# Performance work log

Measured on AMD Instinct MI355X. Metric: run time of the kernel, lower is better.

The kernel has to match this reference:

```python
import math
import jax, jax.numpy as jnp
from jax import lax
import numpy as np

D_MODEL = 1024
BATCH = 8
SEQ = 4096
DEPTH = 1
DEC_BATCH = 128
DEC_SEQ = 1
PAST_LEN = 16384

ATT_HEADS = 8
ATT_KV_HEADS = 2
ATT_GROUP = ATT_HEADS // ATT_KV_HEADS
HEAD_DIM = 64
WINDOW = 128
ATT_BLOCK = WINDOW
ROPE_DIMS = HEAD_DIM // 4
ROPE_THETA = 500000.0
RET_HEADS = 4
RET_DK = 128
RET_DV = 128
RET_CHUNK = 128
RET_THETA = 10000.0
ATT_WIDTH = ATT_HEADS * HEAD_DIM
KV_WIDTH = ATT_KV_HEADS * HEAD_DIM
RET_QK_WIDTH = RET_HEADS * RET_DK
RET_WIDTH = RET_HEADS * RET_DV
MIX_WIDTH = ATT_WIDTH + RET_WIDTH
IN_SPLITS = (ATT_WIDTH, KV_WIDTH, KV_WIDTH, RET_QK_WIDTH, RET_QK_WIDTH, RET_WIDTH, RET_WIDTH)
IN_WIDTH = sum(IN_SPLITS)
D_FF = -(-8 * D_MODEL // (3 * 256)) * 256
DEEPNORM_ALPHA = (2 * DEPTH) ** 0.25
DEEPNORM_BETA = (8 * DEPTH) ** -0.25
LN_EPS = 1e-5
GN_EPS = 1e-6


def layer_norm(x, w, b):
    xf = x.astype(jnp.float32)
    mu = jnp.mean(xf, -1, keepdims=True)
    var = jnp.mean(jnp.square(xf - mu), -1, keepdims=True)
    return ((xf - mu) * lax.rsqrt(var + LN_EPS) * w.astype(jnp.float32) + b.astype(jnp.float32)).astype(x.dtype)


def rope(x, pos, n_rot, theta):
    half = n_rot // 2
    inv = theta ** (-jnp.arange(half, dtype=jnp.float32) / half)
    ang = pos.astype(jnp.float32)[:, None] * inv[None, :]
    cos = jnp.cos(ang)[:, None, :]
    sin = jnp.sin(ang)[:, None, :]
    xf = x.astype(jnp.float32)
    x1 = xf[..., :half]
    x2 = xf[..., half:n_rot]
    out = jnp.concatenate([x1 * cos - x2 * sin, x2 * cos + x1 * sin, xf[..., n_rot:]], -1)
    return out.astype(x.dtype)


def ada_mod(c, w_ada, b_ada):
    m = jax.nn.silu(c) @ w_ada + b_ada
    shift, scale, gate = jnp.split(m, 3, axis=-1)
    return shift[:, None, :], scale[:, None, :], gate[:, None, :]


def project_in(h, w_in):
    z = h @ w_in
    return jnp.split(z, np.cumsum(IN_SPLITS)[:-1].tolist(), axis=-1)


def attend(q, k, v, qpos, kpos, sinks):
    s = jnp.einsum('bnqhgd,bnkhd->bnhgqk', q, k).astype(jnp.float32) * (HEAD_DIM ** -0.5)
    dist = qpos[:, :, None] - kpos[:, None, :]
    mask = (dist >= 0) & (dist <= WINDOW) & (kpos[:, None, :] >= 0)
    s = jnp.where(mask[None, :, None, None], s, -jnp.inf)
    sink = sinks.astype(jnp.float32).reshape(ATT_KV_HEADS, ATT_GROUP)[None, None, :, :, None, None]
    m = jnp.maximum(jnp.max(s, -1, keepdims=True), sink)
    p = jnp.exp(s - m)
    w = p / (jnp.sum(p, -1, keepdims=True) + jnp.exp(sink - m))
    o = jnp.einsum('bnhgqk,bnkhd->bnqhgd', w.astype(v.dtype), v)
    B, N, Lq = o.shape[:3]
    return o.reshape(B, N * Lq, ATT_WIDTH)


def retention_log_decay():
    return jnp.log1p(-jnp.exp(jnp.linspace(math.log(1.0 / 32), math.log(1.0 / 512), RET_HEADS))).astype(jnp.float32)


def retention_chunk(S, q, k, v, log_gamma):
    q = q.astype(jnp.float32)
    k = k.astype(jnp.float32)
    v = v.astype(jnp.float32)
    Sf = S.astype(jnp.float32)
    L = q.shape[1]
    idx = jnp.arange(L, dtype=jnp.float32)
    diff = idx[:, None] - idx[None, :]
    decay = jnp.where(diff[None] >= 0, jnp.exp(log_gamma[:, None, None] * jnp.maximum(diff, 0.0)[None]), 0.0)
    scores = jnp.einsum('bihd,bjhd->bhij', q, k) * decay[None]
    o = jnp.einsum('bhij,bjhe->bihe', scores, v)
    q_dec = q * jnp.exp(log_gamma[None, :] * (idx[:, None] + 1.0))[None, :, :, None]
    o = o + jnp.einsum('bihd,bhde->bihe', q_dec, Sf)
    k_dec = k * jnp.exp(log_gamma[None, :] * (L - 1.0 - idx[:, None]))[None, :, :, None]
    S_new = jnp.exp(log_gamma * L)[None, :, None, None] * Sf + jnp.einsum('bjhd,bjhe->bhde', k_dec, v)
    return S_new.astype(S.dtype), o


def retention_output(o, g, gn_w):
    mu = jnp.mean(o, -1, keepdims=True)
    var = jnp.mean(jnp.square(o - mu), -1, keepdims=True)
    n = ((o - mu) * lax.rsqrt(var + GN_EPS)).reshape(o.shape[0], o.shape[1], RET_WIDTH)
    n = n * gn_w.astype(jnp.float32)
    return (jax.nn.silu(g.astype(jnp.float32)) * n).astype(g.dtype)


def split_heads(q, k, v, rq, rk, rv, pos):
    B, L, _ = q.shape
    q = rope(q.reshape(B, L, ATT_HEADS, HEAD_DIM), pos, ROPE_DIMS, ROPE_THETA)
    k = rope(k.reshape(B, L, ATT_KV_HEADS, HEAD_DIM), pos, ROPE_DIMS, ROPE_THETA)
    v = v.reshape(B, L, ATT_KV_HEADS, HEAD_DIM)
    rq = rope(rq.reshape(B, L, RET_HEADS, RET_DK), pos, RET_DK, RET_THETA)
    rk = rope(rk.reshape(B, L, RET_HEADS, RET_DK), pos, RET_DK, RET_THETA) * (RET_DK ** -0.5)
    rv = rv.reshape(B, L, RET_HEADS, RET_DV)
    return q, k, v, rq, rk, rv


def mixer_prompt(h, w_in, sinks, gn_w, w_out):
    B, S, _ = h.shape
    q, k, v, rq, rk, rv, rg = project_in(h, w_in)
    pos = jnp.arange(S, dtype=jnp.int32)
    q, k, v, rq, rk, rv = split_heads(q, k, v, rq, rk, rv, pos)
    nb = S // ATT_BLOCK
    qb = q.reshape(B, nb, ATT_BLOCK, ATT_KV_HEADS, ATT_GROUP, HEAD_DIM)
    kb = k.reshape(B, nb, ATT_BLOCK, ATT_KV_HEADS, HEAD_DIM)
    vb = v.reshape(B, nb, ATT_BLOCK, ATT_KV_HEADS, HEAD_DIM)
    pad = ((0, 0), (1, 0), (0, 0), (0, 0), (0, 0))
    k_band = jnp.concatenate([jnp.pad(kb, pad)[:, :-1], kb], axis=2)
    v_band = jnp.concatenate([jnp.pad(vb, pad)[:, :-1], vb], axis=2)
    qpos = pos.reshape(nb, ATT_BLOCK)
    kpos = (jnp.arange(nb, dtype=jnp.int32)[:, None] - 1) * ATT_BLOCK + jnp.arange(2 * ATT_BLOCK, dtype=jnp.int32)[None, :]
    att = attend(qb, k_band, v_band, qpos, kpos, sinks)
    nc = S // RET_CHUNK
    to_chunks = lambda t: jnp.moveaxis(t.reshape(B, nc, RET_CHUNK, RET_HEADS, t.shape[-1]), 1, 0)
    log_gamma = retention_log_decay()
    S0 = jnp.zeros((B, RET_HEADS, RET_DK, RET_DV), jnp.float32)
    S_fin, o = lax.scan(lambda st, xs: retention_chunk(st, xs[0], xs[1], xs[2], log_gamma), S0,
                        (to_chunks(rq), to_chunks(rk), to_chunks(rv)))
    o = jnp.moveaxis(o, 0, 1).reshape(B, S, RET_HEADS, RET_DV)
    ret = retention_output(o, rg, gn_w)
    y = jnp.concatenate([att, ret], -1) @ w_out
    return y, k[:, S - WINDOW:], v[:, S - WINDOW:], S_fin


def mixer_sample(h, cache_k, cache_v, state, w_in, sinks, gn_w, w_out):
    B, L, _ = h.shape
    q, k, v, rq, rk, rv, rg = project_in(h, w_in)
    pos = PAST_LEN + jnp.arange(L, dtype=jnp.int32)
    q, k, v, rq, rk, rv = split_heads(q, k, v, rq, rk, rv, pos)
    k_all = jnp.concatenate([cache_k.astype(k.dtype), k], axis=1)
    v_all = jnp.concatenate([cache_v.astype(v.dtype), v], axis=1)
    kpos = PAST_LEN - WINDOW + jnp.arange(WINDOW + L, dtype=jnp.int32)
    att = attend(q.reshape(B, 1, L, ATT_KV_HEADS, ATT_GROUP, HEAD_DIM), k_all[:, None], v_all[:, None],
                 pos[None], kpos[None], sinks)
    S_new, o = retention_chunk(state, rq, rk, rv, retention_log_decay())
    ret = retention_output(o, rg, gn_w)
    y = jnp.concatenate([att, ret], -1) @ w_out
    return y, k_all[:, L:], v_all[:, L:], S_new


def swiglu(h, w_up, w_down):
    g, u = jnp.split(h @ w_up, 2, axis=-1)
    return (jax.nn.silu(g) * u) @ w_down


def setup_inputs(seed: int = 0) -> dict:
    key = jax.random.key(seed)
    ks = jax.random.split(key, 24)
    nrm = lambda k, shape, s: jax.random.normal(k, shape, jnp.float32) * s
    D = D_MODEL
    return {
        'x_prompt': nrm(ks[0], (BATCH, SEQ, D), 1.0),
        'x_sample': nrm(ks[1], (DEC_BATCH, DEC_SEQ, D), 1.0),
        'c_prompt': nrm(ks[2], (BATCH, D), 1.0),
        'c_sample': nrm(ks[3], (DEC_BATCH, D), 1.0),
        'cache_k': nrm(ks[4], (DEPTH, DEC_BATCH, WINDOW, ATT_KV_HEADS, HEAD_DIM), 1.0),
        'cache_v': nrm(ks[5], (DEPTH, DEC_BATCH, WINDOW, ATT_KV_HEADS, HEAD_DIM), 1.0),
        'state_ret': nrm(ks[6], (DEPTH, DEC_BATCH, RET_HEADS, RET_DK, RET_DV), 0.5),
        'w_ada_mix': nrm(ks[7], (DEPTH, D, 3 * D), 0.1 * D ** -0.5),
        'b_ada_mix': nrm(ks[8], (DEPTH, 3 * D), 0.01),
        'w_in': nrm(ks[9], (DEPTH, D, IN_WIDTH), D ** -0.5),
        'att_sinks': nrm(ks[10], (DEPTH, ATT_HEADS), 1.0),
        'ret_gn_w': 1.0 + nrm(ks[11], (DEPTH, RET_WIDTH), 0.01),
        'w_out': nrm(ks[12], (DEPTH, MIX_WIDTH, D), DEEPNORM_BETA * MIX_WIDTH ** -0.5),
        'ln1_w': 1.0 + nrm(ks[13], (DEPTH, D), 0.01),
        'ln1_b': nrm(ks[14], (DEPTH, D), 0.01),
        'w_ada_ffn': nrm(ks[15], (DEPTH, D, 3 * D), 0.1 * D ** -0.5),
        'b_ada_ffn': nrm(ks[16], (DEPTH, 3 * D), 0.01),
        'w_up': nrm(ks[17], (DEPTH, D, 2 * D_FF), D ** -0.5),
        'w_down': nrm(ks[18], (DEPTH, D_FF, D), DEEPNORM_BETA * D_FF ** -0.5),
        'ln2_w': 1.0 + nrm(ks[19], (DEPTH, D), 0.01),
        'ln2_b': nrm(ks[20], (DEPTH, D), 0.01),
    }


def reference(x_prompt, x_sample, c_prompt, c_sample, cache_k, cache_v, state_ret,
              w_ada_mix, b_ada_mix, w_in, att_sinks, ret_gn_w, w_out, ln1_w, ln1_b,
              w_ada_ffn, b_ada_ffn, w_up, w_down, ln2_w, ln2_b):
    yp, ys = x_prompt, x_sample
    kp_l, vp_l, sp_l, ks_l, vs_l, ss_l = [], [], [], [], [], []
    for l in range(DEPTH):
        shp, scp, gtp = ada_mod(c_prompt, w_ada_mix[l], b_ada_mix[l])
        shs, scs, gts = ada_mod(c_sample, w_ada_mix[l], b_ada_mix[l])
        mp, kp, vp, sp = mixer_prompt(yp * (1.0 + scp) + shp, w_in[l], att_sinks[l], ret_gn_w[l], w_out[l])
        ms, ks, vs, ss = mixer_sample(ys * (1.0 + scs) + shs, cache_k[l], cache_v[l], state_ret[l],
                                      w_in[l], att_sinks[l], ret_gn_w[l], w_out[l])
        yp = layer_norm(DEEPNORM_ALPHA * yp + (1.0 + gtp) * mp, ln1_w[l], ln1_b[l])
        ys = layer_norm(DEEPNORM_ALPHA * ys + (1.0 + gts) * ms, ln1_w[l], ln1_b[l])
        shp, scp, gtp = ada_mod(c_prompt, w_ada_ffn[l], b_ada_ffn[l])
        shs, scs, gts = ada_mod(c_sample, w_ada_ffn[l], b_ada_ffn[l])
        fp = swiglu(yp * (1.0 + scp) + shp, w_up[l], w_down[l])
        fs = swiglu(ys * (1.0 + scs) + shs, w_up[l], w_down[l])
        yp = layer_norm(DEEPNORM_ALPHA * yp + (1.0 + gtp) * fp, ln2_w[l], ln2_b[l])
        ys = layer_norm(DEEPNORM_ALPHA * ys + (1.0 + gts) * fs, ln2_w[l], ln2_b[l])
        kp_l.append(kp); vp_l.append(vp); sp_l.append(sp)
        ks_l.append(ks); vs_l.append(vs); ss_l.append(ss)
    new_k_prompt = jnp.stack(kp_l, 0)
    new_v_prompt = jnp.stack(vp_l, 0)
    new_ret_prompt = jnp.stack(sp_l, 0)
    new_k_sample = jnp.stack(ks_l, 0)
    new_v_sample = jnp.stack(vs_l, 0)
    new_ret_sample = jnp.stack(ss_l, 0)
    return (yp, ys, new_k_prompt, new_v_prompt, new_ret_prompt, new_k_sample, new_v_sample, new_ret_sample)
```

## Files before the change

kernel.hip:

```cpp
#include <hip/hip_runtime.h>
#include <hip/hip_cooperative_groups.h>
#include <cstdio>
namespace cg = cooperative_groups;

#define LAS __attribute__((address_space(3)))
typedef unsigned short bf16_t;
typedef short bf16x8 __attribute__((ext_vector_type(8)));
typedef float f32x4 __attribute__((ext_vector_type(4)));
typedef unsigned u32x4 __attribute__((ext_vector_type(4)));
typedef unsigned u32x2 __attribute__((ext_vector_type(2)));

constexpr int DM = 1024, SEQ = 4096, NBATCH = 8, TP = NBATCH * SEQ  , NS = 128, TV = TP + NS  , TPAD = TP + 256  ;
constexpr int INW = 2816, DFF = 2816, PAST = 16384;
constexpr float ALPHA = 1.189207115002721f;
constexpr float RK_SCALE = 0.08838834764831845f;
constexpr size_t O_YP = 0, O_YS = (size_t)TP * DM, O_KP = O_YS + (size_t)NS * DM, O_VP = O_KP + 131072, O_RP = O_VP + 131072,
                 O_KS = O_RP + 524288, O_VS = O_KS + 2097152, O_RS = O_VS + 2097152;
constexpr size_t al256(size_t x) { return (x + 255) & ~(size_t)255; }
constexpr size_t WS_WIN = 0;
constexpr size_t WS_WOUT = WS_WIN + (size_t)INW * DM * 2;
constexpr size_t WS_WUP = WS_WOUT + (size_t)DM * DM * 2;
constexpr size_t WS_WDOWN = WS_WUP + (size_t)2 * DFF * DM * 2;
constexpr size_t WS_WADA = WS_WDOWN + (size_t)DM * DFF * 2;
constexpr size_t WS_SC = WS_WADA + (size_t)6144 * DM * 2;
constexpr size_t WS_MOD = WS_SC + (size_t)256 * DM * 2;
constexpr size_t WS_ROPEA = WS_MOD + (size_t)256 * 6144 * 4;
constexpr size_t WS_ROPER = al256(WS_ROPEA + (size_t)4097 * 16 * 4);
constexpr size_t WS_STAT1 = al256(WS_ROPER + (size_t)4097 * 128 * 4);
constexpr size_t WS_STAT2 = WS_STAT1 + (size_t)TPAD * 2 * 4;
constexpr size_t WS_H = al256(WS_STAT2 + (size_t)TPAD * 2 * 4);
constexpr size_t WS_Z = WS_H + (size_t)TPAD * DM * 2;
constexpr size_t WS_MIX = WS_Z + (size_t)TPAD * INW * 2;
constexpr size_t WS_SST = WS_MIX + (size_t)TPAD * DM * 2;
constexpr size_t WS_BAR = WS_SST + (size_t)1024 * 16384 * 2;
constexpr size_t WS_CNT = WS_BAR + 16384;
constexpr size_t WS_END = WS_CNT + 528 * 64;

struct Params {
    const float *x_prompt, *x_sample, *c_prompt, *c_sample, *cache_k, *cache_v, *state_ret, *w_ada_mix, *b_ada_mix, *w_in, *att_sinks, *ret_gn_w, *w_out,
        *ln1_w, *ln1_b, *w_ada_ffn, *b_ada_ffn, *w_up, *w_down, *ln2_w, *ln2_b;
    float* out; unsigned char* ws;
};

__device__ __forceinline__ unsigned cvt_pk_bf16(float lo, float hi) { unsigned r; asm volatile("v_cvt_pk_bf16_f32 %0, %1, %2" : "=v"(r) : "v"(lo), "v"(hi)); return r; }
__device__ __forceinline__ float bf2f(bf16_t b) { return __uint_as_float(((unsigned)b) << 16); }
__device__ __forceinline__ bf16_t f2bf(float f) { return (bf16_t)(cvt_pk_bf16(f, 0.f) & 0xffffu); }
__device__ __forceinline__ float bflo(unsigned u) { return __uint_as_float(u << 16); }
__device__ __forceinline__ float bfhi(unsigned u) { return __uint_as_float(u & 0xffff0000u); }
__device__ __forceinline__ float silu_f(float v) { return v / (1.f + __expf(-v)); }
__device__ __forceinline__ float log_gamma(int h) {
    return h == 0 ? -0.0317486983145803f : (h == 1 ? -0.012479111952334388f : (h == 2 ? -0.004933717393740471f : -0.0019550348358033506f));
}
__device__ __forceinline__ int att_dim(int p) { if (p >= 16) return p; const int g = p >> 3, j = p & 7; return j < 4 ? 4 * g + j : 8 + 4 * g + (j - 4); }
__device__ __forceinline__ int ret_dim(int p) { const int g = p >> 3, j = p & 7; return j < 4 ? 4 * g + j : 64 + 4 * g + (j - 4); }
__device__ __forceinline__ int in_col(int P) {
    if (P < 640) return (P & ~63) + att_dim(P & 63);
    if (P >= 768 && P < 1792) { const int p = (P - 768) & 127; return P - p + ret_dim(p); }
    return P;
}
__device__ __forceinline__ int up_col(int P) { const int pn = P >> 8, q = P & 255; return q < 128 ? pn * 128 + q : DFF + pn * 128 + (q - 128); }

namespace pg8 {
constexpr int BM = 256, BK = 64, HALF = 128, HTB = HALF * BK * 2, STAGE_BYTES = 8 * HTB, NXCD = 8, WGM = 8;
__device__ __forceinline__ int lds_byte(int r, int c) { const int st = (r >> 4) * 2 + (c >> 5), rr = r & 15, cc = c & 31, ob = rr * 64 + cc * 2; return st * 1024 + (ob ^ (((ob >> 9) & 1) << 5)); }
__device__ __forceinline__ void stage_rc(int b, int& R, int& C) { const int st = b / 1024, sb = b % 1024, swz = sb ^ (((sb >> 9) & 1) << 5); R = (st >> 1) * 16 + swz / 64; C = (st & 1) * 32 + (swz % 64) / 2; }
__device__ __forceinline__ int perm32(int rho) { const int n = rho >> 4, i = rho & 15; return 8 * (i >> 2) + 4 * n + (i & 3); }
struct Unit { int pm, pn; };
struct Gemm { const bf16_t* A; const bf16_t* Bt; int M, N, K; };
struct StaticOrder {
    int nM, nN, nwg, G, c;
    __device__ void init(int M, int N, int G_, int c_) { nM = M / BM; nN = N / BM; nwg = nM * nN; G = G_; c = c_; }
    __device__ bool next(int i, Unit& u) const {
        const long L = (long)i * G + c; if (L >= nwg) return false;
        int wgid = (int)L; { const int q = nwg / NXCD, r = nwg % NXCD, xcd = wgid % NXCD, off = wgid / NXCD; wgid = (xcd < r ? xcd * (q + 1) : r * (q + 1) + (xcd - r) * q) + off; }
        const int nig = WGM * nN, gid = wgid / nig, fm = gid * WGM, gsz = (nM - fm) < WGM ? (nM - fm) : WGM;
        u.pm = fm + ((wgid % nig) % gsz); u.pn = (wgid % nig) / gsz; return true;
    }
};

template <class Epi, class Sched>
__device__ __forceinline__ void gemm_phase(LAS unsigned char* lds, const Gemm g, const Sched& S, const Epi& E) {
    const int tid = threadIdx.x, wid = __builtin_amdgcn_readfirstlane(tid >> 6), lane = tid & 63, wr = wid >> 2, wc = wid & 3, fr = lane & 15, fq = lane >> 4;
    const int K = g.K, nt = K / BK;
    unsigned voffA[2], voffB[2];
#pragma unroll
    for (int i = 0; i < 2; ++i) { int R, C; stage_rc(tid * 16 + i * 8192, R, C); const int Rb = Epi::PERM ? ((R & ~31) + perm32(R & 31)) : R;
        voffA[i] = (unsigned)(R * K + C) * 2u; voffB[i] = (unsigned)(Rb * K + C) * 2u; }
    const size_t kstep = (size_t)(BK * 2);
    const size_t hstep = (size_t)HALF * K * 2;
    const size_t tstep = 2 * hstep;
    const unsigned ldsw = (unsigned)wid * 1024u;
    const int aoff = lds_byte(wr * 64 + fr, fq * 8), boff = lds_byte(wc * 32 + fr, fq * 8);
#define PG8_SA(b, h) (((b) * 2 + (h)) * HTB)
#define PG8_SB(b, h) ((4 + (b) * 2 + (h)) * HTB)
#define PG8_STAGE(bufoff, gbase, voff) do { _Pragma("unroll") for (int _i = 0; _i < 2; ++_i) \
        __builtin_amdgcn_global_load_lds((const unsigned*)((const char*)(gbase) + (voff)[_i]), (LAS unsigned*)(lds + (bufoff) + ldsw + _i * 8192), 16, 0, 0); } while (0)
#define PG8_LDA(dst, b, h) do { _Pragma("unroll") for (int m = 0; m < 4; ++m) _Pragma("unroll") for (int k = 0; k < 2; ++k) dst[m][k] = *(const LAS bf16x8*)(lds + PG8_SA(b, h) + aoff + m * 2048 + k * 1024); } while (0)
#define PG8_LDB(dst, b, h) do { _Pragma("unroll") for (int n = 0; n < 2; ++n) _Pragma("unroll") for (int k = 0; k < 2; ++k) dst[n][k] = *(const LAS bf16x8*)(lds + PG8_SB(b, h) + boff + n * 2048 + k * 1024); } while (0)
#define PG8_MMA(ai, bj, At, Bt) do { __builtin_amdgcn_s_setprio(1); _Pragma("unroll") for (int m = 0; m < 4; ++m) _Pragma("unroll") for (int n = 0; n < 2; ++n) _Pragma("unroll") for (int k = 0; k < 2; ++k) \
        acc[ai][bj][m][n] = __builtin_amdgcn_mfma_f32_16x16x32_bf16(Bt[n][k], At[m][k], acc[ai][bj][m][n], 0, 0, 0); __builtin_amdgcn_s_setprio(0); } while (0)
#define PG8_WAIT_V(n) asm volatile("s_waitcnt vmcnt(" #n ")" ::: "memory")
#define PG8_WAIT_L(n) asm volatile("s_waitcnt lgkmcnt(" #n ")" ::: "memory")
// ... 48 lines not shown
#pragma unroll
        for (int a = 0; a < 2; ++a)
#pragma unroll
            for (int b = 0; b < 2; ++b)
#pragma unroll
                for (int m = 0; m < 4; ++m)
#pragma unroll
                    for (int n = 0; n < 2; ++n) acc[a][b][m][n] = (f32x4){0.f, 0.f, 0.f, 0.f};
        cur = nxt; cA = nA; cB = nB; ++ui;
        if constexpr (Epi::ALIGNED) { if (wr == 1) PG8_BAR; }
    }
    PG8_WAIT_V(0);
    if constexpr (!Epi::ALIGNED) { if (wr == 0) PG8_BAR; }
    PG8_BAR;
#undef PG8_SA
#undef PG8_SB
#undef PG8_STAGE
#undef PG8_LDA
#undef PG8_LDB
#undef PG8_MMA
#undef PG8_WAIT_V
#undef PG8_WAIT_L
#undef PG8_BAR
#undef PG8_SCHED
}
}
using pg8::Unit;

struct EpiAda {
    static constexpr bool PERM = false, ALIGNED = false;
    float* mod; const float* b_mix; const float* b_ffn;
    __device__ __forceinline__ void operator()(const f32x4 (&acc)[2][2][4][2], const Unit& u, int wr, int wc, int fr, int fq) const {
#pragma unroll
        for (int ai = 0; ai < 2; ++ai)
#pragma unroll
            for (int m = 0; m < 4; ++m) {
                const int r = u.pm * 256 + ai * 128 + wr * 64 + m * 16 + fr;
#pragma unroll
                for (int bj = 0; bj < 2; ++bj)
#pragma unroll
                    for (int n = 0; n < 2; ++n) {
                        const int c = u.pn * 256 + bj * 128 + wc * 32 + n * 16 + fq * 4;
                        const f32x4 bv = c < 3072 ? *(const f32x4*)(b_mix + c) : *(const f32x4*)(b_ffn + c - 3072);
                        *(f32x4*)(mod + (size_t)r * 6144 + c) = acc[ai][bj][m][n] + bv;
                    }
            }
    }
};

struct EpiIn {
    static constexpr bool PERM = true, ALIGNED = true;
    bf16_t* Z; const float* ropeA; const float* ropeR; float* out;
    __device__ __forceinline__ void operator()(const f32x4 (&acc)[2][2][4][2], const Unit& u, int wr, int wc, int fr, int fq) const {
#pragma unroll
        for (int bj = 0; bj < 2; ++bj) {
            const int cb128 = u.pn * 256 + bj * 128;
            const int cb = cb128 + wc * 32 + fq * 8;
            const int region = cb128 < 512 ? 0 : (cb128 < 640 ? 1 : (cb128 < 768 ? 2 : (cb128 < 1280 ? 3 : (cb128 < 1792 ? 4 : 5))));
#pragma unroll
            for (int ai = 0; ai < 2; ++ai)
#pragma unroll
                for (int m = 0; m < 4; ++m) {
                    const int r0 = u.pm * 256 + ai * 128 + wr * 64 + m * 16;
                    if (r0 >= TV) continue;
                    const int r = r0 + fr;
                    const int pos = r < TP ? (r & 4095) : 4096;
                    f32x4 v0 = acc[ai][bj][m][0], v1 = acc[ai][bj][m][1];
                    if (region <= 1) {
                        const int p = cb & 63;
                        if (p < 16) {
                            const int grp = p >> 3;
                            const f32x4 cs = *(const f32x4*)(ropeA + pos * 16 + 4 * grp), sn = *(const f32x4*)(ropeA + pos * 16 + 8 + 4 * grp);
                            const f32x4 a = v0 * cs - v1 * sn, b = v1 * cs + v0 * sn; v0 = a; v1 = b;
                        }
                    } else if (region == 3 || region == 4) {
                        const int g = (cb & 127) >> 3;
                        const f32x4 cs = *(const f32x4*)(ropeR + pos * 128 + 4 * g), sn = *(const f32x4*)(ropeR + pos * 128 + 64 + 4 * g);
                        f32x4 a = v0 * cs - v1 * sn, b = v1 * cs + v0 * sn;
                        if (region == 4) { a *= RK_SCALE; b *= RK_SCALE; }
                        v0 = a; v1 = b;
                    }
                    u32x4 pk; pk[0] = cvt_pk_bf16(v0[0], v0[1]); pk[1] = cvt_pk_bf16(v0[2], v0[3]); pk[2] = cvt_pk_bf16(v1[0], v1[1]); pk[3] = cvt_pk_bf16(v1[2], v1[3]);
                    *(u32x4*)(Z + (size_t)r * INW + cb) = pk;
                    if (region == 1 || region == 2) {
                        const int kvh = (cb >> 6) & 1, p = cb & 63;
                        int d0 = p, d1 = p + 4;
                        if (region == 1 && p < 16) { const int grp = p >> 3; d0 = 4 * grp; d1 = 8 + 4 * grp; }
                        float* dst = nullptr;
                        if (r < TP) { if (pos >= SEQ - 128) dst = out + (region == 1 ? O_KP : O_VP) + ((size_t)((r >> 12) * 128 + (pos - (SEQ - 128))) * 2 + kvh) * 64; }
                        else dst = out + (region == 1 ? O_KS : O_VS) + ((size_t)((r - TP) * 128 + 127) * 2 + kvh) * 64;
                        if (dst) { *(f32x4*)(dst + d0) = v0; *(f32x4*)(dst + d1) = v1; }
                    }
                }
        }
    }
};

__device__ __forceinline__ void wait_ge(unsigned* pc, unsigned target, unsigned* tmo) {
    unsigned sp = 0;
    while (__hip_atomic_load(pc, __ATOMIC_RELAXED, __HIP_MEMORY_SCOPE_AGENT) < target) {
        __builtin_amdgcn_s_sleep(1);
        if ((++sp & 1023u) == 0u) { if (__hip_atomic_load(tmo, __ATOMIC_RELAXED, __HIP_MEMORY_SCOPE_AGENT) != 0u) break;
                                    if (sp > (1u << 21)) { __hip_atomic_store(tmo, 1u, __ATOMIC_RELAXED, __HIP_MEMORY_SCOPE_AGENT); break; } }
    }
}
template <bool BASE_BF16, bool OUT_BF16>
struct EpiLn {
    static constexpr bool PERM = false, ALIGNED = true;
    const void* base; void* Y; const float* mod; int gate_off; float* stat; unsigned* cnt; const float* lw; const float* lb; bf16_t* H; int h_off; unsigned* tmo;
    __device__ __forceinline__ void operator()(f32x4 (&acc)[2][2][4][2], const Unit& u, int wr, int wc, int fr, int fq) const {
        const float* mrow = mod + (size_t)(128 + (u.pm >> 4)) * 6144 + u.pn * 256;
        const size_t torg = (size_t)u.pm * 256 * DM + u.pn * 256;
        const float* tbf = (const float*)base + torg; const bf16_t* tbh = (const bf16_t*)base + torg; float* tyf = (float*)Y + torg; bf16_t* tyh = (bf16_t*)Y + torg; float* ts = stat + (size_t)u.pm * 512;
        const unsigned lo = (unsigned)((wr * 64 + fr) * DM + wc * 32 + fq * 4), lc = (unsigned)(wc * 32 + fq * 4), lrw = (unsigned)(wr * 64 + fr);
        f32x4 gv[2][2];
#pragma unroll
        for (int bj = 0; bj < 2; ++bj)
#pragma unroll
            for (int n = 0; n < 2; ++n) gv[bj][n] = 1.f + *(const f32x4*)(mrow + gate_off + lc + (bj * 128 + n * 16));
        float sv[8], ssv[8];
        unsigned lod[2] = {lo, lo};
#pragma unroll
        for (int k = 0; k < 8; ++k) {
            const int ai = k >> 2, m = k & 3;
            const unsigned lk = lod[k & 1];
            float s = 0.f, ss = 0.f;
#pragma unroll
            for (int bj = 0; bj < 2; ++bj)
#pragma unroll
                for (int n = 0; n < 2; ++n) {
                    f32x4 xv;
                    if constexpr (BASE_BF16) { const u32x2 xb = *(const u32x2*)(tbh + lk + ((ai * 128 + m * 16) * DM + bj * 128 + n * 16)); xv = (f32x4){bflo(xb[0]), bfhi(xb[0]), bflo(xb[1]), bfhi(xb[1])}; }
                    else xv = *(const f32x4*)(tbf + lk + ((ai * 128 + m * 16) * DM + bj * 128 + n * 16));
                    const f32x4 res = ALPHA * xv + gv[bj][n] * acc[ai][bj][m][n];
                    acc[ai][bj][m][n] = res;
                    s += res[0] + res[1] + res[2] + res[3];
                    ss += res[0] * res[0] + res[1] * res[1] + res[2] * res[2] + res[3] * res[3];
                }
            sv[k] = s; ssv[k] = ss;
            asm volatile("" : "+v"(lod[k & 1]) : "v"(s));
        }
#pragma unroll
        for (int k = 0; k < 8; ++k) {
            float s = sv[k], ss = ssv[k];
            s += __shfl_xor(s, 16); ss += __shfl_xor(ss, 16);
            s += __shfl_xor(s, 32); ss += __shfl_xor(ss, 32);
// ... 403 lines not shown
        for (int w = 0; w < 128; ++w) o += scs[hd * 132 + w] * cv[(w * 2 + kvh) * 64 + d];
        mixrow[hd * 64 + d] = f2bf(o);
    }
    for (int i = tid; i < 127 * 32; i += 512) {
        *(f32x4*)(p.out + O_KS + (size_t)b * 16384 + i * 4) = *(const f32x4*)(ck + 128 + i * 4);
        *(f32x4*)(p.out + O_VS + (size_t)b * 16384 + i * 4) = *(const f32x4*)(cv + 128 + i * 4);
    }
    __syncthreads();
}
__device__ __forceinline__ void sample_ret(const Params& p, unsigned char* shm, int item) {
    const int tid = threadIdx.x, b = item >> 2, h = item & 3;
    const bf16_t* zrow = (const bf16_t*)(p.ws + WS_Z) + (size_t)(TP + b) * INW; bf16_t* mixrow = (bf16_t*)(p.ws + WS_MIX) + (size_t)(TP + b) * DM;
    float* sm = (float*)shm;
    float* rqn = sm;
    float* rkn = rqn + 128;
    float* red = rkn + 128;
    float* qkp = red + 512;
    float* ov = qkp + 4;
    if (tid < 128) { const int dn = ret_dim(tid); rqn[dn] = bf2f(zrow[768 + h * 128 + tid]); rkn[dn] = bf2f(zrow[1280 + h * 128 + tid]); }
    __syncthreads();
    const float gm = __expf(log_gamma(h));
    const int e = tid & 127, dq = tid >> 7;
    const float* sp = p.state_ret + ((size_t)(b * 4 + h) * 128 + dq * 32) * 128 + e;
    float* so = p.out + O_RS + ((size_t)(b * 4 + h) * 128 + dq * 32) * 128 + e;
    const float ve = bf2f(zrow[1792 + h * 128 + e]);
    float sv[32];
#pragma unroll
    for (int d = 0; d < 32; ++d) sv[d] = sp[d * 128];
    float part = 0.f, qk = 0.f;
#pragma unroll
    for (int d = 0; d < 32; ++d) { const float qd = rqn[dq * 32 + d], kd = rkn[dq * 32 + d]; part += qd * sv[d]; qk += qd * kd; so[d * 128] = gm * sv[d] + kd * ve; }
    red[dq * 128 + e] = part; if (e == 0) qkp[dq] = qk;
    __syncthreads();
    if (tid < 128) ov[tid] = (qkp[0] + qkp[1] + qkp[2] + qkp[3]) * ve + gm * (red[e] + red[128 + e] + red[256 + e] + red[384 + e]);
    __syncthreads();
    if (tid < 64) {
        const float o0 = ov[tid], o1 = ov[tid + 64];
        float sum = o0 + o1;
#pragma unroll
        for (int o = 32; o >= 1; o >>= 1) sum += __shfl_xor(sum, o);
        const float mu = sum * (1.f / 128.f);
        float vs = (o0 - mu) * (o0 - mu) + (o1 - mu) * (o1 - mu);
#pragma unroll
        for (int o = 32; o >= 1; o >>= 1) vs += __shfl_xor(vs, o);
        const float rstd = rsqrtf(vs * (1.f / 128.f) + 1e-6f);
#pragma unroll
        for (int k = 0; k < 2; ++k) { const int ee = tid + 64 * k; const float gz = bf2f(zrow[2304 + h * 128 + ee]);
            mixrow[512 + h * 128 + ee] = f2bf(((k ? o1 : o0) - mu) * rstd * p.ret_gn_w[h * 128 + ee] * silu_f(gz)); }
    }
    __syncthreads();
}

template <int NB>
__device__ __forceinline__ void sg_mma(const bf16_t* arow, const bf16_t* b0, const bf16_t* b1, int K, f32x4& acc0, f32x4& acc1) {
#pragma unroll 8
    for (int k = 0; k < K; k += 32) {
        const bf16x8 a = *(const bf16x8*)(arow + k);
        const bf16x8 w0 = *(const bf16x8*)(b0 + k);
        acc0 = __builtin_amdgcn_mfma_f32_16x16x32_bf16(w0, a, acc0, 0, 0, 0);
        if (NB == 2) { const bf16x8 w1 = *(const bf16x8*)(b1 + k); acc1 = __builtin_amdgcn_mfma_f32_16x16x32_bf16(w1, a, acc1, 0, 0, 0); }
    }
}
__device__ __forceinline__ void sg_ln(const Params& p, int item, const bf16_t* A, const bf16_t* Bt, int K, const float* base, int gate_off, float* stat, unsigned* cnt,
                                      const float* lw, const float* lb, bf16_t* H, int h_off) {
    const int tid = threadIdx.x, wid = tid >> 6, lane = tid & 63, lr = lane & 15, g = lane >> 4;
    const int n0 = item * 16, m = 16 * wid + lr;
    f32x4 acc = (f32x4){0.f, 0.f, 0.f, 0.f}, dummy = acc;
    sg_mma<1>(A + (size_t)(TP + m) * K + 8 * g, Bt + (size_t)(n0 + lr) * K + 8 * g, nullptr, K, acc, dummy);
    const int c = n0 + 4 * g;
    const float* mrow = (const float*)(p.ws + WS_MOD) + (size_t)m * 6144;
    const f32x4 xv = *(const f32x4*)(base + (size_t)m * DM + c), gv = *(const f32x4*)(mrow + gate_off + c);
    const f32x4 res = ALPHA * xv + (1.f + gv) * acc;
    float s = res[0] + res[1] + res[2] + res[3], ss = res[0] * res[0] + res[1] * res[1] + res[2] * res[2] + res[3] * res[3];
    s += __shfl_xor(s, 16); ss += __shfl_xor(ss, 16); s += __shfl_xor(s, 32); ss += __shfl_xor(ss, 32);
    if (g == 0) { __hip_atomic_fetch_add(stat + 2 * (TP + m), s, __ATOMIC_RELAXED, __HIP_MEMORY_SCOPE_AGENT); __hip_atomic_fetch_add(stat + 2 * (TP + m) + 1, ss, __ATOMIC_RELAXED, __HIP_MEMORY_SCOPE_AGENT); }
    asm volatile("s_waitcnt vmcnt(0)" ::: "memory");
    unsigned* pc = cnt + wid * 16;
    if (lane == 0) __hip_atomic_fetch_add(pc, 1u, __ATOMIC_RELAXED, __HIP_MEMORY_SCOPE_AGENT);
    wait_ge(pc, 64u, (unsigned*)(p.ws + WS_CNT) + 527 * 16 + 8);
    asm volatile("" ::: "memory");
    const float sa = __hip_atomic_load(stat + 2 * (TP + m), __ATOMIC_RELAXED, __HIP_MEMORY_SCOPE_AGENT), sb = __hip_atomic_load(stat + 2 * (TP + m) + 1, __ATOMIC_RELAXED, __HIP_MEMORY_SCOPE_AGENT);
    const float mu = sa * (1.f / 1024.f), var = sb * (1.f / 1024.f) - mu * mu, rstd = rsqrtf(fmaxf(var, 0.f) + 1e-5f);
    const f32x4 y = (res - mu) * rstd * *(const f32x4*)(lw + c) + *(const f32x4*)(lb + c);
    *(f32x4*)(p.out + O_YS + (size_t)m * DM + c) = y;
    if (H) { const f32x4 hv = y * (1.f + *(const f32x4*)(mrow + h_off + 1024 + c)) + *(const f32x4*)(mrow + h_off + c);
             u32x2 o; o[0] = cvt_pk_bf16(hv[0], hv[1]); o[1] = cvt_pk_bf16(hv[2], hv[3]); *(u32x2*)(H + (size_t)(TP + m) * DM + c) = o; }
}
__device__ __forceinline__ void sg_up(const Params& p, int item) {
    const int tid = threadIdx.x, wid = tid >> 6, lane = tid & 63, lr = lane & 15, g = lane >> 4;
    const int n0 = item * 16, m = 16 * wid + lr, pn = n0 >> 7, off = n0 & 127;
    const bf16_t* A = (const bf16_t*)(p.ws + WS_H); const bf16_t* Bt = (const bf16_t*)(p.ws + WS_WUP);
    f32x4 ag = (f32x4){0.f, 0.f, 0.f, 0.f}, au = ag;
    sg_mma<2>(A + (size_t)(TP + m) * DM + 8 * g, Bt + (size_t)(256 * pn + off + lr) * DM + 8 * g, Bt + (size_t)(256 * pn + 128 + off + lr) * DM + 8 * g, DM, ag, au);
    u32x2 o; o[0] = cvt_pk_bf16(silu_f(ag[0]) * au[0], silu_f(ag[1]) * au[1]); o[1] = cvt_pk_bf16(silu_f(ag[2]) * au[2], silu_f(ag[3]) * au[3]);
    *(u32x2*)((bf16_t*)(p.ws + WS_Z) + (size_t)(TP + m) * DFF + n0 + 4 * g) = o;
}

#define XB_TMO      128
#define XB_XCNT(j)  (256  + 64 * (j))
#define XB_XSUB(j)  (1280 + 64 * (j))
#define XB_XGEN(j)  (2304 + 64 * (j))
#define XB_TOP      3328
#define XB_TOPGEN   3392
#define XCD_BAR_WORDS 3456
#define XB_SPIN_CAP (1u << 18)
__device__ __forceinline__ unsigned xb_ld(unsigned* p)              { return __hip_atomic_load(p, __ATOMIC_RELAXED, __HIP_MEMORY_SCOPE_AGENT); }
__device__ __forceinline__ unsigned xb_add(unsigned* p, unsigned v) { return __hip_atomic_fetch_add(p, v, __ATOMIC_RELAXED, __HIP_MEMORY_SCOPE_AGENT); }
__device__ __forceinline__ unsigned xb_xcc_id() { return (unsigned)__builtin_amdgcn_s_getreg((3 << 11) | 20) & 0xFu; }
#define XB_SPIN(cond, bar) do { unsigned _sp = 0; while (cond) { __builtin_amdgcn_s_sleep(1); \
    if ((++_sp & 255u) == 0u) { if (xb_ld(&(bar)[XB_TMO])) break; if (_sp > XB_SPIN_CAP) { atomicAdd(&(bar)[XB_TMO], 1u); break; } } } } while (0)
struct XcdBarrier { unsigned* bar; unsigned x; volatile LAS unsigned* st; };
__device__ __forceinline__ XcdBarrier xcd_barrier_post(unsigned* bar, volatile LAS unsigned* st) {
    XcdBarrier b; b.bar = bar; b.x = xb_xcc_id(); b.st = st;
    if (threadIdx.x == 0) (void)xb_add(&bar[XB_XCNT(b.x)], 1u);
    return b;
}
__device__ __forceinline__ void xcd_barrier_complete(unsigned* bar, unsigned x, unsigned& nloc, unsigned& nx) {
    const unsigned G = gridDim.x * gridDim.y * gridDim.z;
    unsigned sum, cnt, mine, sp = 0u;
    for (;;) {
        sum = 0u; cnt = 0u; mine = 0u;
#pragma unroll
        for (unsigned j = 0; j < 16; ++j) { const unsigned c = xb_ld(&bar[XB_XCNT(j)]); sum += c; cnt += (c > 0u) ? 1u : 0u; mine = (j == x) ? c : mine; }
        if (sum == G) break;
        __builtin_amdgcn_s_sleep(1);
        if ((++sp & 255u) == 0u) { if (xb_ld(&bar[XB_TMO])) break; if (sp > XB_SPIN_CAP) { atomicAdd(&bar[XB_TMO], 1u); break; } }
    }
    nloc = mine > 0u ? mine : 1u; nx = cnt > 0u ? cnt : 1u;
}
__device__ __forceinline__ void xcd_barrier(const XcdBarrier& b) {
    asm volatile("s_waitcnt vmcnt(0)" ::: "memory");
    __syncthreads();
    if (threadIdx.x == 0) {
        unsigned* bar = b.bar;
        __builtin_amdgcn_s_waitcnt(0);
        unsigned nloc = b.st[0], nx = b.st[1];
        if (nloc == 0u) { xcd_barrier_complete(bar, b.x, nloc, nx); b.st[0] = nloc; b.st[1] = nx; }
        const unsigned old = xb_add(&bar[XB_XSUB(b.x)], 1u);
        const unsigned gen = old / nloc;
        if (old + 1u == (gen + 1u) * nloc) {
            __builtin_amdgcn_fence(__ATOMIC_RELEASE, "agent");
            asm volatile("s_waitcnt vmcnt(0)" ::: "memory");
            const unsigned og = xb_add(&bar[XB_TOP], 1u);
            const unsigned tg = og / nx;
            if (og + 1u == (tg + 1u) * nx) xb_add(&bar[XB_TOPGEN], 1u);
            else XB_SPIN(xb_ld(&bar[XB_TOPGEN]) == tg, bar);
// ... 4 lines not shown
            XB_SPIN(xb_ld(&bar[XB_XGEN(b.x)]) == gen, bar);
            __builtin_amdgcn_fence(__ATOMIC_ACQUIRE, "agent");
            asm volatile("s_waitcnt vmcnt(0)" ::: "memory");
        }
    }
    __syncthreads();
}

typedef __attribute__((address_space(4))) const unsigned char* kptr_t;
__device__ __forceinline__ Params load_params() {
#if defined(__HIP_DEVICE_COMPILE__)
    kptr_t k = (kptr_t)__builtin_amdgcn_kernarg_segment_ptr();
    asm volatile("" : "+s"(k));
    Params r;
    __builtin_memcpy(&r, (const __attribute__((address_space(4))) void*)k, sizeof(Params));
    return r;
#else
    return Params{};
#endif
}
__global__ void __launch_bounds__(512, 2) fwd(Params p_arg, int ph_lo, int ph_hi, int coop) {
    extern __shared__ __attribute__((aligned(16))) unsigned char shm[];
    cg::grid_group grid = cg::this_grid();
    LAS unsigned char* lds = (LAS unsigned char*)shm;
    const int G = gridDim.x, bid = blockIdx.x;
    volatile LAS unsigned* bst = (volatile LAS unsigned*)(lds + 131072);
    if (threadIdx.x < 4) bst[threadIdx.x] = 0u;
    __syncthreads();
    (void)xcd_barrier_post((unsigned*)(p_arg.ws + WS_BAR), bst);
    if (coop > 1) grid.sync();
#define GSYNC() do { XcdBarrier xb_; xb_.bar = (unsigned*)(load_params().ws + WS_BAR); xb_.x = xb_xcc_id(); xb_.st = (volatile LAS unsigned*)((LAS unsigned char*)shm + 131072); xcd_barrier(xb_); } while (0)
#ifndef ONLY
#define ONLY -1
#endif
#ifndef REP_PH
#define REP_PH -1
#endif
#ifndef REP_SYNC
#define REP_SYNC 0
#endif
#define PH_BEGIN(n) if ((ONLY < 0 || ONLY == n) && ph_lo <= n && n < ph_hi) { if (n > ph_lo && coop) GSYNC(); for (int rep_ = 0; rep_ < (REP_PH == n ? 2 : 1); ++rep_) { if (rep_) GSYNC(); const Params p = load_params();
#define PH_END } }
    for (int i_ = 0; i_ < REP_SYNC; ++i_) GSYNC();
    PH_BEGIN(0) { prep_tiles(p, shm, 768 + bid, 1152, G); prep_misc(p); } PH_END
    PH_BEGIN(1) { if (bid >= 24) prep_tiles(p, shm, bid - 24, 768, G - 24);
                  pg8::Gemm g{(const bf16_t*)(p.ws + WS_SC), (const bf16_t*)(p.ws + WS_WADA), 256, 6144, DM}; pg8::StaticOrder S; S.init(g.M, g.N, G, bid);
                  EpiAda E{(float*)(p.ws + WS_MOD), p.b_ada_mix, p.b_ada_ffn}; pg8::gemm_phase(lds, g, S, E); } PH_END
    PH_BEGIN(2) phase_modulate(p); PH_END
    PH_BEGIN(3) { pg8::Gemm g{(const bf16_t*)(p.ws + WS_H), (const bf16_t*)(p.ws + WS_WIN), TPAD, INW, DM}; pg8::StaticOrder S; S.init(g.M, g.N, G, bid);
                  EpiIn E{(bf16_t*)(p.ws + WS_Z), (const float*)(p.ws + WS_ROPEA), (const float*)(p.ws + WS_ROPER), p.out}; pg8::gemm_phase(lds, g, S, E); } PH_END
    PH_BEGIN(4) { for (int it = bid; it < 1024; it += G) retu_item(p, shm, it); for (int it = bid; it < 512; it += G) attn_item(p, shm, it); for (int it = G - 1 - bid; it < 512; it += G) sample_ret(p, shm, it); for (int it = bid; it < 128; it += G) sample_att(p, shm, it); } PH_END
    PH_BEGIN(5) phase_scan(p); PH_END
    PH_BEGIN(6) for (int it = bid; it < 1024; it += G) reto_item(p, shm, it); PH_END
    PH_BEGIN(7) { for (int it = G - 1 - bid; it < 64; it += G) sg_ln(p, it, (const bf16_t*)(p.ws + WS_MIX), (const bf16_t*)(p.ws + WS_WOUT), DM, p.x_sample, 2048, (float*)(p.ws + WS_STAT1),
                                                                       (unsigned*)(p.ws + WS_CNT) + 512 * 16, p.ln1_w, p.ln1_b, (bf16_t*)(p.ws + WS_H), 3072);
                  pg8::Gemm g{(const bf16_t*)(p.ws + WS_MIX), (const bf16_t*)(p.ws + WS_WOUT), TP, DM, DM}; pg8::StaticOrder S; S.init(g.M, g.N, G, bid);
                  EpiLn<false, true> E{p.x_prompt, p.ws + WS_MIX, (const float*)(p.ws + WS_MOD), 2048, (float*)(p.ws + WS_STAT1), (unsigned*)(p.ws + WS_CNT), p.ln1_w, p.ln1_b, (bf16_t*)(p.ws + WS_H), 3072, (unsigned*)(p.ws + WS_CNT) + 527 * 16 + 8};
                  pg8::gemm_phase(lds, g, S, E); } PH_END
    PH_BEGIN(9) { for (int it = G - 1 - bid; it < 176; it += G) sg_up(p, it);
                  pg8::Gemm g{(const bf16_t*)(p.ws + WS_H), (const bf16_t*)(p.ws + WS_WUP), TP, 2 * DFF, DM}; pg8::StaticOrder S; S.init(g.M, g.N, G, bid);
                  EpiUp E{(bf16_t*)(p.ws + WS_Z)}; pg8::gemm_phase(lds, g, S, E); } PH_END
    PH_BEGIN(10) { for (int it = G - 1 - bid; it < 64; it += G) sg_ln(p, it, (const bf16_t*)(p.ws + WS_Z), (const bf16_t*)(p.ws + WS_WDOWN), DFF, p.out + O_YS, 3072 + 2048, (float*)(p.ws + WS_STAT2),
                                                                        (unsigned*)(p.ws + WS_CNT) + 520 * 16, p.ln2_w, p.ln2_b, nullptr, 0);
                   pg8::Gemm g{(const bf16_t*)(p.ws + WS_Z), (const bf16_t*)(p.ws + WS_WDOWN), TP, DM, DFF}; pg8::StaticOrder S; S.init(g.M, g.N, G, bid);
                   EpiLn<true, false> E{p.ws + WS_MIX, p.out, (const float*)(p.ws + WS_MOD), 3072 + 2048, (float*)(p.ws + WS_STAT2), (unsigned*)(p.ws + WS_CNT) + 256 * 16, p.ln2_w, p.ln2_b, nullptr, 0, (unsigned*)(p.ws + WS_CNT) + 527 * 16 + 8};
                   pg8::gemm_phase(lds, g, S, E); } PH_END
}

extern "C" void kernel_launch(void* const* d_in, const int* in_sizes, int n_in, void* d_out, int out_size, void* d_ws, size_t ws_size, hipStream_t stream) {
    constexpr int LDS_BYTES = 131072 + 64;
    static int grid = 0;
    if (!grid) {
        int dev = 0, cus = 0, per_cu = 0;
        (void)hipGetDevice(&dev);
        (void)hipDeviceGetAttribute(&cus, hipDeviceAttributeMultiprocessorCount, dev);
        (void)hipFuncSetAttribute((const void*)fwd, hipFuncAttributeMaxDynamicSharedMemorySize, LDS_BYTES);
        (void)hipOccupancyMaxActiveBlocksPerMultiprocessor(&per_cu, (const void*)fwd, 512, LDS_BYTES);
        grid = cus > 0 ? cus : 256;
        if (ws_size < WS_END) fprintf(stderr, "kernel_launch: workspace too small: %zu < %zu\n", ws_size, (size_t)WS_END);
        fprintf(stderr, "kernel_launch: cus %d per_cu %d grid %d ws %zu need %zu\n", cus, per_cu, grid, ws_size, (size_t)WS_END);
    }
    Params p{};
    const float** f = (const float**)&p;
    for (int i = 0; i < 21; ++i) f[i] = (const float*)d_in[i];
    p.out = (float*)d_out; p.ws = (unsigned char*)d_ws;
#ifndef MULTI_LAUNCH
    (void)hipMemsetAsync((unsigned char*)d_ws + WS_BAR, 0, 16384, stream);
    int lo = 0, hi = 12, coop = 1;
    void* args[] = {&p, &lo, &hi, &coop};
    hipError_t e = hipLaunchCooperativeKernel((const void*)fwd, dim3(grid), dim3(512), args, LDS_BYTES, stream);
    if (e != hipSuccess) fprintf(stderr, "cooperative launch failed: %s (grid %d)\n", hipGetErrorString(e), grid);
#else
    for (int ph = 0; ph < 12; ++ph) hipLaunchKernelGGL(fwd, dim3(grid), dim3(512), LDS_BYTES, stream, p, ph, ph + 1, 0);
#endif
}
```

Before: 1.305 ms.

## Split-K sample-path GEMMs across warps with LDS reduction, prefetch rope tables in epilogue

The per-item sample-token GEMMs (sg_mma) no longer give each warp its own 16-row block over the full K. Each warp now takes a K-slice for all 128 rows, and partial accumulators are reduced through shared memory with barriers. This is meant to raise memory-level parallelism on the weight stream and cut per-warp serial K length, at the cost of extra syncs and LDS traffic. The input-projection epilogue also hoists per-column region logic and software-prefetches rope cos/sin for the next row group, and silu uses a fast reciprocal.

```diff
diff --git a/kernel.hip b/kernel.hip
--- a/kernel.hip
+++ b/kernel.hip
@@ -47,7 +47,7 @@
 __device__ __forceinline__ bf16_t f2bf(float f) { return (bf16_t)(cvt_pk_bf16(f, 0.f) & 0xffffu); }
 __device__ __forceinline__ float bflo(unsigned u) { return __uint_as_float(u << 16); }
 __device__ __forceinline__ float bfhi(unsigned u) { return __uint_as_float(u & 0xffff0000u); }
-__device__ __forceinline__ float silu_f(float v) { return v / (1.f + __expf(-v)); }
+__device__ __forceinline__ float silu_f(float v) { return v * __builtin_amdgcn_rcpf(1.f + __expf(-v)); }
 __device__ __forceinline__ float log_gamma(int h) {
     return h == 0 ? -0.0317486983145803f : (h == 1 ? -0.012479111952334388f : (h == 2 ? -0.004933717393740471f : -0.0019550348358033506f));
 }
@@ -202,46 +202,55 @@
     static constexpr bool PERM = true, ALIGNED = true;
     bf16_t* Z; const float* ropeA; const float* ropeR; float* out;
     __device__ __forceinline__ void operator()(const f32x4 (&acc)[2][2][4][2], const Unit& u, int wr, int wc, int fr, int fq) const {
+        int region[2], cbv[2]; const float* tab[2]; int tstride[2], toff[2]; bool rot[2];
 #pragma unroll
         for (int bj = 0; bj < 2; ++bj) {
             const int cb128 = u.pn * 256 + bj * 128;
-            const int cb = cb128 + wc * 32 + fq * 8;
-            const int region = cb128 < 512 ? 0 : (cb128 < 640 ? 1 : (cb128 < 768 ? 2 : (cb128 < 1280 ? 3 : (cb128 < 1792 ? 4 : 5))));
-#pragma unroll
-            for (int ai = 0; ai < 2; ++ai)
-#pragma unroll
-                for (int m = 0; m < 4; ++m) {
-                    const int r0 = u.pm * 256 + ai * 128 + wr * 64 + m * 16;
-                    if (r0 >= TV) continue;
-                    const int r = r0 + fr;
-                    const int pos = r < TP ? (r & 4095) : 4096;
-                    f32x4 v0 = acc[ai][bj][m][0], v1 = acc[ai][bj][m][1];
-                    if (region <= 1) {
-                        const int p = cb & 63;
-                        if (p < 16) {
-                            const int grp = p >> 3;
-                            const f32x4 cs = *(const f32x4*)(ropeA + pos * 16 + 4 * grp), sn = *(const f32x4*)(ropeA + pos * 16 + 8 + 4 * grp);
-                            const f32x4 a = v0 * cs - v1 * sn, b = v1 * cs + v0 * sn; v0 = a; v1 = b;
-                        }
-                    } else if (region == 3 || region == 4) {
-                        const int g = (cb & 127) >> 3;
-                        const f32x4 cs = *(const f32x4*)(ropeR + pos * 128 + 4 * g), sn = *(const f32x4*)(ropeR + pos * 128 + 64 + 4 * g);
-                        f32x4 a = v0 * cs - v1 * sn, b = v1 * cs + v0 * sn;
-                        if (region == 4) { a *= RK_SCALE; b *= RK_SCALE; }
-                        v0 = a; v1 = b;
-                    }
-                    u32x4 pk; pk[0] = cvt_pk_bf16(v0[0], v0[1]); pk[1] = cvt_pk_bf16(v0[2], v0[3]); pk[2] = cvt_pk_bf16(v1[0], v1[1]); pk[3] = cvt_pk_bf16(v1[2], v1[3]);
-                    *(u32x4*)(Z + (size_t)r * INW + cb) = pk;
-                    if (region == 1 || region == 2) {
-                        const int kvh = (cb >> 6) & 1, p = cb & 63;
-                        int d0 = p, d1 = p + 4;
-                        if (region == 1 && p < 16) { const int grp = p >> 3; d0 = 4 * grp; d1 = 8 + 4 * grp; }
-                        float* dst = nullptr;
-                        if (r < TP) { if (pos >= SEQ - 128) dst = out + (region == 1 ? O_KP : O_VP) + ((size_t)((r >> 12) * 128 + (pos - (SEQ - 128))) * 2 + kvh) * 64; }
-                        else dst = out + (region == 1 ? O_KS : O_VS) + ((size_t)((r - TP) * 128 + 127) * 2 + kvh) * 64;
-                        if (dst) { *(f32x4*)(dst + d0) = v0; *(f32x4*)(dst + d1) = v1; }
-                    }
+            const int cb = cb128 + wc * 32 + fq * 8; cbv[bj] = cb;
+            region[bj] = cb128 < 512 ? 0 : (cb128 < 640 ? 1 : (cb128 < 768 ? 2 : (cb128 < 1280 ? 3 : (cb128 < 1792 ? 4 : 5))));
+            if (region[bj] <= 1) { const int p = cb & 63; rot[bj] = p < 16; tab[bj] = ropeA; tstride[bj] = 16; toff[bj] = 4 * (p >> 3); }
+            else if (region[bj] == 3 || region[bj] == 4) { rot[bj] = true; tab[bj] = ropeR; tstride[bj] = 128; toff[bj] = 4 * ((cb & 127) >> 3); }
+            else { rot[bj] = false; tab[bj] = ropeR; tstride[bj] = 128; toff[bj] = 0; }
+        }
+        f32x4 csn[2], snn[2];
+        auto load_tab = [&](int k) {
+            const int r0 = u.pm * 256 + (k >> 2) * 128 + wr * 64 + (k & 3) * 16;
+            const int r = r0 + fr, pos = r < TP ? (r & 4095) : 4096;
+#pragma unroll
+            for (int bj = 0; bj < 2; ++bj) if (rot[bj] && r0 < TV) { const float* t = tab[bj] + pos * tstride[bj] + toff[bj]; csn[bj] = *(const f32x4*)t; snn[bj] = *(const f32x4*)(t + (tstride[bj] >> 1)); }
+        };
+        load_tab(0);
+#pragma unroll
+        for (int k = 0; k < 8; ++k) {
+            const int ai = k >> 2, m = k & 3;
+            const int r0 = u.pm * 256 + ai * 128 + wr * 64 + m * 16;
+            const f32x4 cs0 = csn[0], cs1 = csn[1], sn0 = snn[0], sn1 = snn[1];
+            if (k < 7) load_tab(k + 1);
+            if (r0 >= TV) continue;
+            const int r = r0 + fr;
+            const int pos = r < TP ? (r & 4095) : 4096;
+#pragma unroll
+            for (int bj = 0; bj < 2; ++bj) {
+                const int cb = cbv[bj];
+                f32x4 v0 = acc[ai][bj][m][0], v1 = acc[ai][bj][m][1];
+                if (rot[bj]) {
+                    const f32x4 cs = bj ? cs1 : cs0, sn = bj ? sn1 : sn0;
+                    f32x4 a = v0 * cs - v1 * sn, b = v1 * cs + v0 * sn;
+                    if (region[bj] == 4) { a *= RK_SCALE; b *= RK_SCALE; }
+                    v0 = a; v1 = b;
                 }
+                u32x4 pk; pk[0] = cvt_pk_bf16(v0[0], v0[1]); pk[1] = cvt_pk_bf16(v0[2], v0[3]); pk[2] = cvt_pk_bf16(v1[0], v1[1]); pk[3] = cvt_pk_bf16(v1[2], v1[3]);
+                *(u32x4*)(Z + (size_t)r * INW + cb) = pk;
+                if (region[bj] == 1 || region[bj] == 2) {
+                    const int kvh = (cb >> 6) & 1, p = cb & 63;
+                    int d0 = p, d1 = p + 4;
+                    if (region[bj] == 1 && p < 16) { const int grp = p >> 3; d0 = 4 * grp; d1 = 8 + 4 * grp; }
+                    float* dst = nullptr;
+                    if (r < TP) { if (pos >= SEQ - 128) dst = out + (region[bj] == 1 ? O_KP : O_VP) + ((size_t)((r >> 12) * 128 + (pos - (SEQ - 128))) * 2 + kvh) * 64; }
+                    else dst = out + (region[bj] == 1 ? O_KS : O_VS) + ((size_t)((r - TP) * 128 + 127) * 2 + kvh) * 64;
+                    if (dst) { *(f32x4*)(dst + d0) = v0; *(f32x4*)(dst + d1) = v1; }
+                }
+            }
         }
     }
 };
@@ -751,21 +760,48 @@
 }
 
 template <int NB>
-__device__ __forceinline__ void sg_mma(const bf16_t* arow, const bf16_t* b0, const bf16_t* b1, int K, f32x4& acc0, f32x4& acc1) {
-#pragma unroll 8
-    for (int k = 0; k < K; k += 32) {
-        const bf16x8 a = *(const bf16x8*)(arow + k);
+__device__ __forceinline__ void sg_mma(unsigned char* shm, const bf16_t* A, const bf16_t* b0, const bf16_t* b1, int K, f32x4& out0, f32x4& out1) {
+    const int tid = threadIdx.x, wid = tid >> 6, lane = tid & 63, lr = lane & 15, g = lane >> 4;
+    const int ks = K >> 3;
+    const bf16_t* ap = A + (size_t)(TP + lr) * K + 8 * g + wid * ks;
+    b0 += wid * ks; if (NB == 2) b1 += wid * ks;
+    f32x4 acc[8][NB];
+#pragma unroll
+    for (int rg = 0; rg < 8; ++rg)
+#pragma unroll
+        for (int nb = 0; nb < NB; ++nb) acc[rg][nb] = (f32x4){0.f, 0.f, 0.f, 0.f};
+    for (int k = 0; k < ks; k += 32) {
         const bf16x8 w0 = *(const bf16x8*)(b0 + k);
-        acc0 = __builtin_amdgcn_mfma_f32_16x16x32_bf16(w0, a, acc0, 0, 0, 0);
-        if (NB == 2) { const bf16x8 w1 = *(const bf16x8*)(b1 + k); acc1 = __builtin_amdgcn_mfma_f32_16x16x32_bf16(w1, a, acc1, 0, 0, 0); }
-    }
-}
-__device__ __forceinline__ void sg_ln(const Params& p, int item, const bf16_t* A, const bf16_t* Bt, int K, const float* base, int gate_off, float* stat, unsigned* cnt,
+        bf16x8 w1 = w0; if (NB == 2) w1 = *(const bf16x8*)(b1 + k);
+        bf16x8 a[8];
+#pragma unroll
+        for (int rg = 0; rg < 8; ++rg) a[rg] = *(const bf16x8*)(ap + (size_t)(16 * rg) * K + k);
+#pragma unroll
+        for (int rg = 0; rg < 8; ++rg) {
+            acc[rg][0] = __builtin_amdgcn_mfma_f32_16x16x32_bf16(w0, a[rg], acc[rg][0], 0, 0, 0);
+            if (NB == 2) acc[rg][NB - 1] = __builtin_amdgcn_mfma_f32_16x16x32_bf16(w1, a[rg], acc[rg][NB - 1], 0, 0, 0);
+        }
+    }
+    f32x4* red = (f32x4*)shm;
+#pragma unroll
+    for (int nb = 0; nb < NB; ++nb) {
+        __syncthreads();
+#pragma unroll
+        for (int rg = 0; rg < 8; ++rg) red[(wid * 8 + rg) * 64 + lane] = acc[rg][nb];
+        __syncthreads();
+        f32x4 sum = red[(0 * 8 + wid) * 64 + lane];
+#pragma unroll
+        for (int w = 1; w < 8; ++w) sum += red[(w * 8 + wid) * 64 + lane];
+        if (nb == 0) out0 = sum; else out1 = sum;
+    }
+    __syncthreads();
+}
+__device__ __forceinline__ void sg_ln(const Params& p, unsigned char* shm, int item, const bf16_t* A, const bf16_t* Bt, int K, const float* base, int gate_off, float* stat, unsigned* cnt,
                                       const float* lw, const float* lb, bf16_t* H, int h_off) {
     const int tid = threadIdx.x, wid = tid >> 6, lane = tid & 63, lr = lane & 15, g = lane >> 4;
     const int n0 = item * 16, m = 16 * wid + lr;
     f32x4 acc = (f32x4){0.f, 0.f, 0.f, 0.f}, dummy = acc;
-    sg_mma<1>(A + (size_t)(TP + m) * K + 8 * g, Bt + (size_t)(n0 + lr) * K + 8 * g, nullptr, K, acc, dummy);
+    sg_mma<1>(shm, A, Bt + (size_t)(n0 + lr) * K + 8 * g, nullptr, K, acc, dummy);
     const int c = n0 + 4 * g;
     const float* mrow = (const float*)(p.ws + WS_MOD) + (size_t)m * 6144;
     const f32x4 xv = *(const f32x4*)(base + (size_t)m * DM + c), gv = *(const f32x4*)(mrow + gate_off + c);
@@ -785,12 +821,12 @@
     if (H) { const f32x4 hv = y * (1.f + *(const f32x4*)(mrow + h_off + 1024 + c)) + *(const f32x4*)(mrow + h_off + c);
              u32x2 o; o[0] = cvt_pk_bf16(hv[0], hv[1]); o[1] = cvt_pk_bf16(hv[2], hv[3]); *(u32x2*)(H + (size_t)(TP + m) * DM + c) = o; }
 }
-__device__ __forceinline__ void sg_up(const Params& p, int item) {
+__device__ __forceinline__ void sg_up(const Params& p, unsigned char* shm, int item) {
     const int tid = threadIdx.x, wid = tid >> 6, lane = tid & 63, lr = lane & 15, g = lane >> 4;
     const int n0 = item * 16, m = 16 * wid + lr, pn = n0 >> 7, off = n0 & 127;
     const bf16_t* A = (const bf16_t*)(p.ws + WS_H); const bf16_t* Bt = (const bf16_t*)(p.ws + WS_WUP);
     f32x4 ag = (f32x4){0.f, 0.f, 0.f, 0.f}, au = ag;
-    sg_mma<2>(A + (size_t)(TP + m) * DM + 8 * g, Bt + (size_t)(256 * pn + off + lr) * DM + 8 * g, Bt + (size_t)(256 * pn + 128 + off + lr) * DM + 8 * g, DM, ag, au);
+    sg_mma<2>(shm, A, Bt + (size_t)(256 * pn + off + lr) * DM + 8 * g, Bt + (size_t)(256 * pn + 128 + off + lr) * DM + 8 * g, DM, ag, au);
     u32x2 o; o[0] = cvt_pk_bf16(silu_f(ag[0]) * au[0], silu_f(ag[1]) * au[1]); o[1] = cvt_pk_bf16(silu_f(ag[2]) * au[2], silu_f(ag[3]) * au[3]);
     *(u32x2*)((bf16_t*)(p.ws + WS_Z) + (size_t)(TP + m) * DFF + n0 + 4 * g) = o;
 }
@@ -901,15 +937,15 @@
     PH_BEGIN(4) { for (int it = bid; it < 1024; it += G) retu_item(p, shm, it); for (int it = bid; it < 512; it += G) attn_item(p, shm, it); for (int it = G - 1 - bid; it < 512; it += G) sample_ret(p, shm, it); for (int it = bid; it < 128; it += G) sample_att(p, shm, it); } PH_END
     PH_BEGIN(5) phase_scan(p); PH_END
     PH_BEGIN(6) for (int it = bid; it < 1024; it += G) reto_item(p, shm, it); PH_END
-    PH_BEGIN(7) { for (int it = G - 1 - bid; it < 64; it += G) sg_ln(p, it, (const bf16_t*)(p.ws + WS_MIX), (const bf16_t*)(p.ws + WS_WOUT), DM, p.x_sample, 2048, (float*)(p.ws + WS_STAT1),
+    PH_BEGIN(7) { for (int it = G - 1 - bid; it < 64; it += G) sg_ln(p, shm, it, (const bf16_t*)(p.ws + WS_MIX), (const bf16_t*)(p.ws + WS_WOUT), DM, p.x_sample, 2048, (float*)(p.ws + WS_STAT1),
                                                                        (unsigned*)(p.ws + WS_CNT) + 512 * 16, p.ln1_w, p.ln1_b, (bf16_t*)(p.ws + WS_H), 3072);
                   pg8::Gemm g{(const bf16_t*)(p.ws + WS_MIX), (const bf16_t*)(p.ws + WS_WOUT), TP, DM, DM}; pg8::StaticOrder S; S.init(g.M, g.N, G, bid);
                   EpiLn<false, true> E{p.x_prompt, p.ws + WS_MIX, (const float*)(p.ws + WS_MOD), 2048, (float*)(p.ws + WS_STAT1), (unsigned*)(p.ws + WS_CNT), p.ln1_w, p.ln1_b, (bf16_t*)(p.ws + WS_H), 3072, (unsigned*)(p.ws + WS_CNT) + 527 * 16 + 8};
                   pg8::gemm_phase(lds, g, S, E); } PH_END
-    PH_BEGIN(9) { for (int it = G - 1 - bid; it < 176; it += G) sg_up(p, it);
+    PH_BEGIN(9) { for (int it = G - 1 - bid; it < 176; it += G) sg_up(p, shm, it);
                   pg8::Gemm g{(const bf16_t*)(p.ws + WS_H), (const bf16_t*)(p.ws + WS_WUP), TP, 2 * DFF, DM}; pg8::StaticOrder S; S.init(g.M, g.N, G, bid);
                   EpiUp E{(bf16_t*)(p.ws + WS_Z)}; pg8::gemm_phase(lds, g, S, E); } PH_END
-    PH_BEGIN(10) { for (int it = G - 1 - bid; it < 64; it += G) sg_ln(p, it, (const bf16_t*)(p.ws + WS_Z), (const bf16_t*)(p.ws + WS_WDOWN), DFF, p.out + O_YS, 3072 + 2048, (float*)(p.ws + WS_STAT2),
+    PH_BEGIN(10) { for (int it = G - 1 - bid; it < 64; it += G) sg_ln(p, shm, it, (const bf16_t*)(p.ws + WS_Z), (const bf16_t*)(p.ws + WS_WDOWN), DFF, p.out + O_YS, 3072 + 2048, (float*)(p.ws + WS_STAT2),
                                                                         (unsigned*)(p.ws + WS_CNT) + 520 * 16, p.ln2_w, p.ln2_b, nullptr, 0);
                    pg8::Gemm g{(const bf16_t*)(p.ws + WS_Z), (const bf16_t*)(p.ws + WS_WDOWN), TP, DM, DFF}; pg8::StaticOrder S; S.init(g.M, g.N, G, bid);
                    EpiLn<true, false> E{p.ws + WS_MIX, p.out, (const float*)(p.ws + WS_MOD), 3072 + 2048, (float*)(p.ws + WS_STAT2), (unsigned*)(p.ws + WS_CNT) + 256 * 16, p.ln2_w, p.ln2_b, nullptr, 0, (unsigned*)(p.ws + WS_CNT) + 527 * 16 + 8};
```

Result: faster. 1.242 ms (-4.8%).
